# Kernel optimization log

Hardware: AMD Instinct MI355X
Metric: run time of the kernel (lower is better)

The kernel has to match this reference:

```python
"""Bidirectional hybrid encoder block with parallel head groups (Hymba-style).

Each layer computes:
  1. RMSNorm -> ONE combined input projection whose columns are split among
     (a) a dilated sliding-window attention group (8 heads x 64, rotary, LongNet
         mixture of (window, dilation) = (128,1),(512,4),(2048,16), centred,
         per-pattern outputs merged by their softmax denominators), and
     (b) a bidirectional RG-LRU group (512 channels in 8 blocks: centred width-4
         depthwise conv, forward and backward RG-LRU scans with separate gates /
         decays, summed, then multiplied by a GeLU gate branch).
     Group outputs are concatenated and sent through ONE output projection; residual add.
  2. RMSNorm -> 4-head cross-attention into 256 memory tokens; residual add.
  3. RMSNorm -> squared-ReLU MLP (4 * D_MODEL hidden); residual add.
A final RMSNorm follows the stack.

Inputs: x (BATCH, SEQ, D_MODEL) f32, mem (BATCH, 256, D_MODEL) f32,
positions (BATCH, SEQ) int32, per-layer parameters stacked on a leading DEPTH axis.
Output: (BATCH, SEQ, D_MODEL).
"""
import jax, jax.numpy as jnp
from jax import lax

D_MODEL = 1024
BATCH = 4
SEQ = 4096
DEPTH = 1

N_ATTN_HEADS = 8
HEAD_DIM = 64
ATTN_WIDTH = N_ATTN_HEADS * HEAD_DIM
N_RG_BLOCKS = 8
RG_WIDTH = 512
RG_BLOCK = RG_WIDTH // N_RG_BLOCKS
MIX_WIDTH = ATTN_WIDTH + RG_WIDTH
IN_COLS = 3 * ATTN_WIDTH + 2 * RG_WIDTH
DILATED_PATTERNS = ((128, 1), (512, 4), (2048, 16))
BAND_BLOCK = 64
ROPE_THETA = 10000.0
CONV_WIDTH = 4
CONV_PAD_LEFT = 2
CONV_PAD_RIGHT = 1
RG_C = 8.0
N_MEM = 256
N_CROSS_HEADS = 4
CROSS_HEAD_DIM = 128
CROSS_WIDTH = N_CROSS_HEADS * CROSS_HEAD_DIM
D_FF = 4 * D_MODEL
NORM_EPS = 1e-6
NEG_BIG = -1e30


def rmsnorm(x, g):
    xf = x.astype(jnp.float32)
    return xf * lax.rsqrt(jnp.mean(xf * xf, axis=-1, keepdims=True) + NORM_EPS) * g.astype(jnp.float32)


def rope(t, positions):
    half = t.shape[-1] // 2
    inv_freq = ROPE_THETA ** (-jnp.arange(half, dtype=jnp.float32) / half)
    ang = positions.astype(jnp.float32)[..., None] * inv_freq
    cos = jnp.cos(ang)[:, :, None, :]
    sin = jnp.sin(ang)[:, :, None, :]
    t1, t2 = t[..., :half], t[..., half:]
    return jnp.concatenate([t1 * cos - t2 * sin, t1 * sin + t2 * cos], axis=-1)


def banded_window_attention(q, k, v, radius):
    """Centred sliding-window softmax attention |i - j| <= radius over the last-but-one axis.
    q, k, v: (..., L, Dh). Returns normalised output (..., L, Dh) and log-sum-exp (..., L).
    Queries are grouped in blocks of BAND_BLOCK; each block sees its own and both neighbouring key blocks."""
    L, dh = q.shape[-2], q.shape[-1]
    blk = BAND_BLOCK
    nb = -(-L // blk)
    Lp = nb * blk
    lead = q.shape[:-2]
    nlead = len(lead)
    qb = jnp.pad(q, [(0, 0)] * nlead + [(0, Lp - L), (0, 0)]).reshape(*lead, nb, blk, dh)
    pad_both = [(0, 0)] * nlead + [(blk, Lp - L + blk), (0, 0)]
    kb = jnp.pad(k, pad_both).reshape(*lead, nb + 2, blk, dh)
    vb = jnp.pad(v, pad_both).reshape(*lead, nb + 2, blk, dh)
    kn = jnp.concatenate([kb[..., :-2, :, :], kb[..., 1:-1, :, :], kb[..., 2:, :, :]], axis=-2)
    vn = jnp.concatenate([vb[..., :-2, :, :], vb[..., 1:-1, :, :], vb[..., 2:, :, :]], axis=-2)
    s = jnp.einsum('...nqd,...nkd->...nqk', qb, kn) * (dh ** -0.5)
    qpos = jnp.arange(nb)[:, None] * blk + jnp.arange(blk)[None, :]
    kpos = (jnp.arange(nb)[:, None] - 1) * blk + jnp.arange(3 * blk)[None, :]
    dist = qpos[:, :, None] - kpos[:, None, :]
    valid = (jnp.abs(dist) <= radius) & (kpos[:, None, :] >= 0) & (kpos[:, None, :] < L)
    s = jnp.where(valid, s, NEG_BIG)
    m = jnp.max(s, axis=-1, keepdims=True)
    p = jnp.exp(s - m)
    denom = jnp.sum(p, axis=-1, keepdims=True)
    o = jnp.einsum('...nqk,...nkd->...nqd', p, vn) / denom
    lse = (m + jnp.log(denom))[..., 0]
    o = o.reshape(*lead, Lp, dh)[..., :L, :]
    lse = lse.reshape(*lead, Lp)[..., :L]
    return o, lse


def dilated_mixture_attention(q, k, v):
    """LongNet mixture of dilated centred windows. q, k, v: (B, S, H, Dh) float32.
    For dilation d, query t attends to t + j*d, |j*d| <= window/2; keys are gathered by
    stride (split into d residue classes, each a dense subsequence of length S/d)."""
    B, S, H, dh = q.shape
    outs, lses = [], []
    for window, dil in DILATED_PATTERNS:
        L = S // dil

        def to_classes(t):
            return t.reshape(B, L, dil, H, dh).transpose(0, 2, 3, 1, 4)

        o, lse = banded_window_attention(to_classes(q), to_classes(k), to_classes(v), window // (2 * dil))
        outs.append(o.transpose(0, 3, 1, 2, 4).reshape(B, S, H, dh))
        lses.append(lse.transpose(0, 3, 1, 2).reshape(B, S, H))
    w = jax.nn.softmax(jnp.stack(lses, axis=0), axis=0)
    return jnp.sum(w[..., None] * jnp.stack(outs, axis=0), axis=0)


def centred_depthwise_conv(u, w, b):
    out = lax.conv_general_dilated(
        u, w[:, None, :].astype(u.dtype), window_strides=(1,),
        padding=[(CONV_PAD_LEFT, CONV_PAD_RIGHT)],
        dimension_numbers=('NWC', 'WIO', 'NWC'),
        feature_group_count=u.shape[-1])
    return out + b


def _linear_recurrence_combine(c1, c2):
    a1, b1 = c1
    a2, b2 = c2
    return a1 * a2, a2 * b1 + b2


def bidirectional_rglru(u, a_w, a_b, x_w, x_b, lam):
    """u: (B, S, RG_WIDTH). a_w, x_w: (2, G, blk, blk); a_b, x_b: (2, G, blk); lam: (2, RG_WIDTH).
    Direction 0 scans forward, direction 1 backward; results summed."""
    B, S, _ = u.shape
    ug = u.reshape(B, S, N_RG_BLOCKS, RG_BLOCK)
    r = jax.nn.sigmoid(jnp.einsum('bsgi,zgij->zbsgj', ug, a_w) + a_b[:, None, None]).reshape(2, B, S, RG_WIDTH)
    i = jax.nn.sigmoid(jnp.einsum('bsgi,zgij->zbsgj', ug, x_w) + x_b[:, None, None]).reshape(2, B, S, RG_WIDTH)
    log_a = -RG_C * r * jax.nn.softplus(-lam.astype(jnp.float32))[:, None, None, :]
    a = jnp.exp(log_a)
    b = jnp.sqrt(-jnp.expm1(2.0 * log_a)) * (i * u[None])
    _, h_f = lax.associative_scan(_linear_recurrence_combine, (a[0], b[0]), axis=1)
    _, h_b = lax.associative_scan(_linear_recurrence_combine, (a[1], b[1]), axis=1, reverse=True)
    return h_f + h_b


def memory_cross_attention(xn, memn, wq, wk, wv, wo):
    B, S, _ = xn.shape
    M = memn.shape[1]
    q = (xn @ wq).reshape(B, S, N_CROSS_HEADS, CROSS_HEAD_DIM)
    k = (memn @ wk).reshape(B, M, N_CROSS_HEADS, CROSS_HEAD_DIM)
    v = (memn @ wv).reshape(B, M, N_CROSS_HEADS, CROSS_HEAD_DIM)
    s = jnp.einsum('bshd,bmhd->bhsm', q, k) * (CROSS_HEAD_DIM ** -0.5)
    p = jax.nn.softmax(s, axis=-1)
    o = jnp.einsum('bhsm,bmhd->bshd', p, v).reshape(B, S, CROSS_WIDTH)
    return o @ wo


def setup_inputs(seed: int = 0) -> dict:
    key = jax.random.key(seed)
    ks = jax.random.split(key, 24)
    f32 = jnp.float32

    def nrm(k, shape, scale):
        return jax.random.normal(k, shape, f32) * scale

    def gain(k, shape):
        return 1.0 + 0.05 * jax.random.normal(k, shape, f32)

    lam_u = jax.random.uniform(ks[11], (DEPTH, 2, RG_WIDTH), f32, minval=0.9, maxval=0.999)
    a0 = lam_u ** (1.0 / RG_C)
    rg_lambda = jnp.log(a0) - jnp.log1p(-a0)
    return {
        "x": nrm(ks[0], (BATCH, SEQ, D_MODEL), 1.0),
        "mem": nrm(ks[1], (BATCH, N_MEM, D_MODEL), 1.0),
        "positions": jnp.broadcast_to(jnp.arange(SEQ, dtype=jnp.int32), (BATCH, SEQ)),
        "norm_mix_g": gain(ks[2], (DEPTH, D_MODEL)),
        "w_in": nrm(ks[3], (DEPTH, D_MODEL, IN_COLS), D_MODEL ** -0.5),
        "conv_w": nrm(ks[4], (DEPTH, CONV_WIDTH, RG_WIDTH), CONV_WIDTH ** -0.5),
        "conv_b": nrm(ks[5], (DEPTH, RG_WIDTH), 0.01),
        "rg_a_w": nrm(ks[6], (DEPTH, 2, N_RG_BLOCKS, RG_BLOCK, RG_BLOCK), RG_BLOCK ** -0.5),
        "rg_a_b": nrm(ks[7], (DEPTH, 2, N_RG_BLOCKS, RG_BLOCK), 0.01),
        "rg_x_w": nrm(ks[8], (DEPTH, 2, N_RG_BLOCKS, RG_BLOCK, RG_BLOCK), RG_BLOCK ** -0.5),
        "rg_x_b": nrm(ks[9], (DEPTH, 2, N_RG_BLOCKS, RG_BLOCK), 0.01),
        "rg_lambda": rg_lambda,
        "w_out": nrm(ks[10], (DEPTH, MIX_WIDTH, D_MODEL), MIX_WIDTH ** -0.5),
        "norm_cross_g": gain(ks[12], (DEPTH, D_MODEL)),
        "norm_mem_g": gain(ks[13], (DEPTH, D_MODEL)),
        "w_cq": nrm(ks[14], (DEPTH, D_MODEL, CROSS_WIDTH), D_MODEL ** -0.5),
        "w_ck": nrm(ks[15], (DEPTH, D_MODEL, CROSS_WIDTH), D_MODEL ** -0.5),
        "w_cv": nrm(ks[16], (DEPTH, D_MODEL, CROSS_WIDTH), D_MODEL ** -0.5),
        "w_co": nrm(ks[17], (DEPTH, CROSS_WIDTH, D_MODEL), CROSS_WIDTH ** -0.5),
        "norm_mlp_g": gain(ks[18], (DEPTH, D_MODEL)),
        "w_mlp_in": nrm(ks[19], (DEPTH, D_MODEL, D_FF), D_MODEL ** -0.5),
        "w_mlp_out": nrm(ks[20], (DEPTH, D_FF, D_MODEL), D_FF ** -0.5),
        "norm_final_g": gain(ks[21], (D_MODEL,)),
    }


def reference(x, mem, positions, norm_mix_g, w_in, conv_w, conv_b, rg_a_w, rg_a_b, rg_x_w, rg_x_b,
              rg_lambda, w_out, norm_cross_g, norm_mem_g, w_cq, w_ck, w_cv, w_co,
              norm_mlp_g, w_mlp_in, w_mlp_out, norm_final_g):
    B, S, _ = x.shape
    h = x.astype(jnp.float32)
    memf = mem.astype(jnp.float32)
    for l in range(DEPTH):
        xn = rmsnorm(h, norm_mix_g[l])
        proj = xn @ w_in[l]
        q, k, v, u, y = jnp.split(proj, [ATTN_WIDTH, 2 * ATTN_WIDTH, 3 * ATTN_WIDTH,
                                         3 * ATTN_WIDTH + RG_WIDTH], axis=-1)
        q = rope(q.reshape(B, S, N_ATTN_HEADS, HEAD_DIM), positions)
        k = rope(k.reshape(B, S, N_ATTN_HEADS, HEAD_DIM), positions)
        v = v.reshape(B, S, N_ATTN_HEADS, HEAD_DIM)
        attn = dilated_mixture_attention(q, k, v).reshape(B, S, ATTN_WIDTH)
        uc = centred_depthwise_conv(u, conv_w[l], conv_b[l])
        rec = bidirectional_rglru(uc, rg_a_w[l], rg_a_b[l], rg_x_w[l], rg_x_b[l], rg_lambda[l]) * jax.nn.gelu(y)
        h = h + jnp.concatenate([attn, rec], axis=-1) @ w_out[l]
        h = h + memory_cross_attention(rmsnorm(h, norm_cross_g[l]), rmsnorm(memf, norm_mem_g[l]),
                                       w_cq[l], w_ck[l], w_cv[l], w_co[l])
        hid = jnp.square(jax.nn.relu(rmsnorm(h, norm_mlp_g[l]) @ w_mlp_in[l]))
        h = h + hid @ w_mlp_out[l]
    return rmsnorm(h, norm_final_g).astype(x.dtype)
```

## Files before the change

kernel.hip:

```cpp
#include <hip/hip_runtime.h>
#include <cstdio>
#include <cstdint>
#include <cmath>

constexpr int NB = 4, SEQ = 4096, DM = 1024, NT = NB * SEQ, FF = 4096, NMEM = 256;
constexpr float NORM_EPS = 1e-6f;
constexpr float QSCALE = 0.125f * 1.4426950408889634f;
constexpr float CSCALE = 0.08838834764831845f * 1.4426950408889634f;

namespace pg8 {
#define PG8_LAS __attribute__((address_space(3)))
typedef unsigned short bf16_t;
typedef short bf16x8 __attribute__((ext_vector_type(8)));
typedef float f32x4 __attribute__((ext_vector_type(4)));
typedef float f32x2 __attribute__((ext_vector_type(2)));
typedef unsigned u32x4 __attribute__((ext_vector_type(4)));
typedef unsigned u32x2 __attribute__((ext_vector_type(2)));
constexpr int BM = 256, BK = 64, HALF = 128, HTB = HALF * BK * 2  , STAGE_BYTES = 8 * HTB, NXCD = 8, WGM = 8;

__host__ __device__ __forceinline__ int lds_byte(int r, int c) { const int st = (r >> 4) * 2 + (c >> 5), rr = r & 15, cc = c & 31, ob = rr * 64 + cc * 2; return st * 1024 + (ob ^ (((ob >> 9) & 1) << 5)); }
__host__ __device__ __forceinline__ void stage_rc(int b, int& R, int& C) { const int st = b / 1024, sb = b % 1024, swz = sb ^ (((sb >> 9) & 1) << 5); R = (st >> 1) * 16 + swz / 64; C = (st & 1) * 32 + (swz % 64) / 2; }
__host__ __device__ __forceinline__ int perm32(int rho) { const int n = rho >> 4, i = rho & 15; return 8 * (i >> 2) + 4 * n + (i & 3); }
__host__ __device__ __forceinline__ int perm_id(int R) { return R; }
__host__ __device__ __forceinline__ int perm_std(int R) { return (R & ~31) + perm32(R & 31); }
// ... 277 lines not shown
            PG8_WAIT_V(6); PG8_BAR; PG8_MMA(1, 1, At, B1); PG8_BAR;
            }
        }
        if constexpr (ALIGN_EPI) { if (wr == 0) PG8_BAR; }
        if constexpr (!Epi::AFTER_DRAIN) { E(acc, cur, wr, wc, fr, fq); S.done(cur); }
        if (!has_next) break;
#pragma unroll
        for (int a = 0; a < 2; ++a)
#pragma unroll
            for (int b = 0; b < 2; ++b)
#pragma unroll
                for (int m = 0; m < 4; ++m)
#pragma unroll
                    for (int n = 0; n < 2; ++n) acc[a][b][m][n] = (f32x4){0.f, 0.f, 0.f, 0.f};
        cur = nxt; cA = nA; cB = nB; ++ui;
        if constexpr (ALIGN_EPI) { if (wr == 1) PG8_BAR; }
    }
    PG8_WAIT_V(0);
    if constexpr (!ALIGN_EPI) { if (wr == 0) PG8_BAR; }
    PG8_BAR;
    if constexpr (Epi::AFTER_DRAIN) { E.fused(acc, cur, wr, wc, fr, fq, lds, wid, lane); S.done(cur); }
#undef PG8_BASEA
#undef PG8_BASEB
#undef PG8_SA
#undef PG8_SB
#undef PG8_STAGE
#undef PG8_LDA
#undef PG8_LDB
#undef PG8_MMA
#undef PG8_WAIT_V
#undef PG8_WAIT_L
#undef PG8_BAR
#undef PG8_SCHED
}
}

constexpr int NWAVES = 8;
#ifndef MK_N_LAUNCHES
#define MK_N_LAUNCHES 1
#endif
constexpr int N_PHASES = 10;
constexpr int N_LAUNCHES = MK_N_LAUNCHES;

constexpr size_t MiB = 1u << 20, KiB = 1u << 10;
constexpr size_t WS_CTL = 0, CTL_ZERO_BYTES = 32 * KiB;
constexpr size_t WS_RS0 = 1 * MiB, WS_RSM = 1 * MiB + 64 * KiB;
constexpr size_t WS_SSQ1 = 2 * MiB, WS_SSQ2 = 3 * MiB;
constexpr size_t WS_SUMM = 4 * MiB;
constexpr size_t WS_TAB = 6 * MiB;
constexpr size_t WS_WIN = 10 * MiB, WS_WCKV = 15 * MiB;
constexpr size_t WS_WOUT = 17 * MiB, WS_WCQN = 19 * MiB, WS_WCO = 20 * MiB;
constexpr size_t WS_WMI = 21 * MiB, WS_WMO = 29 * MiB;
constexpr size_t WS_BTS = 37 * MiB, WS_BTO = 45 * MiB;
constexpr size_t WS_KVM = 53 * MiB, WS_RGW = 55 * MiB;
constexpr size_t WS_XB = 56 * MiB, WS_MEMB = 88 * MiB;
constexpr size_t WS_MIX = 90 * MiB;
constexpr size_t WS_Q = 122 * MiB, WS_K = 138 * MiB, WS_V = 154 * MiB, WS_U = 170 * MiB, WS_G = 186 * MiB;
constexpr size_t WS_OP = 202 * MiB;
constexpr size_t WS_HID = 122 * MiB;
constexpr size_t WS_LSE = 250 * MiB;
constexpr size_t WS_END = 252 * MiB;
static_assert(WS_WIN + (size_t)2560 * 1024 * 2 == WS_WCKV && WS_XB + (size_t)NT * 1024 * 2 == WS_MEMB && WS_HID + (size_t)NT * FF * 2 == WS_LSE, "d_ws map");
constexpr int CW_BAR = 4096;

constexpr int RING_OFF = 0, RING_BYTES = 131072;
constexpr int SCRATCH_BYTES = 139264;
constexpr int LDSCTL_OFF = SCRATCH_BYTES, MISC_OFF = LDSCTL_OFF + 320;
constexpr int LDS_BYTES = SCRATCH_BYTES + 1024;
static_assert(MISC_OFF + 128 <= LDS_BYTES, "LDS map");

#define GAS __attribute__((address_space(1)))
#define LAS __attribute__((address_space(3)))
typedef unsigned short bf16;
typedef unsigned v4u __attribute__((ext_vector_type(4)));
typedef float f32x4 __attribute__((ext_vector_type(4)));
typedef GAS unsigned gu32;
#define RLX_AGENT __ATOMIC_RELAXED, __HIP_MEMORY_SCOPE_AGENT
#define LDS_WAIT() asm volatile("s_waitcnt lgkmcnt(0)" ::: "memory")
#define VM_WAIT() asm volatile("s_waitcnt vmcnt(0)" ::: "memory")
__device__ __forceinline__ unsigned f2bf(float f) { unsigned u = __builtin_bit_cast(unsigned, f); return (u + 0x7fffu + ((u >> 16) & 1u)) >> 16; }
__device__ __forceinline__ unsigned pk2(float lo, float hi) { return f2bf(lo) | (f2bf(hi) << 16); }
__device__ __forceinline__ float bf2f(unsigned short b) { return __builtin_bit_cast(float, (unsigned)b << 16); }
__device__ __forceinline__ float bflo(unsigned w) { return __builtin_bit_cast(float, w << 16); }
__device__ __forceinline__ float bfhi(unsigned w) { return __builtin_bit_cast(float, w & 0xffff0000u); }

#define XB_TMO      128
#define XB_XCNT(j)  (256  + 64 * (j))
#define XB_XSUB(j)  (1280 + 64 * (j))
#define XB_XGEN(j)  (2304 + 64 * (j))
#define XB_TOP      3328
#define XB_TOPGEN   3392
#define XCD_BAR_WORDS 3456
#define XB_SPIN_CAP (1u << 18)

__device__ __forceinline__ unsigned xb_ld(unsigned* p)              { return __hip_atomic_load(p, __ATOMIC_RELAXED, __HIP_MEMORY_SCOPE_AGENT); }
__device__ __forceinline__ unsigned xb_add(unsigned* p, unsigned v) { return __hip_atomic_fetch_add(p, v, __ATOMIC_RELAXED, __HIP_MEMORY_SCOPE_AGENT); }
__device__ __forceinline__ unsigned xb_xcc_id() { return (unsigned)__builtin_amdgcn_s_getreg((3 << 11) | 20) & 0xFu; }
#define XB_SPIN(cond, bar) do { unsigned _sp = 0; while (cond) { __builtin_amdgcn_s_sleep(1); \
    if ((++_sp & 255u) == 0u) { if (xb_ld(&(bar)[XB_TMO])) break; if (_sp > XB_SPIN_CAP) { atomicAdd(&(bar)[XB_TMO], 1u); break; } } } } while (0)

struct XcdBarrier {
    unsigned* bar; unsigned x;
    volatile LAS unsigned* st;
};
__device__ __forceinline__ XcdBarrier xcd_barrier_post(unsigned* bar, volatile LAS unsigned* st, bool tid0) {
    XcdBarrier b; b.bar = bar; b.x = xb_xcc_id(); b.st = st;
    if (tid0) (void)xb_add(&bar[XB_XCNT(b.x)], 1u);
// ... 60 lines not shown
}
__device__ __forceinline__ float wave_max(float v) {
#pragma unroll
    for (int o = 1; o < 64; o <<= 1) v = fmaxf(v, __shfl_xor(v, o));
    return v;
}

__device__ __forceinline__ void p0_transpose_item(const float* W, const float* gain, int K, int N, bf16* WT, int row_off, LAS float* scr, int item, int lane) {
    const int nblk = N / 32, kb = item / nblk, nb = item % nblk, k0 = 64 * kb, n0 = 32 * nb;
#pragma unroll 8
    for (int i = 0; i < 32; ++i) { const int kk = 2 * i + (lane >> 5); const float gv = gain ? gain[k0 + kk] : 1.f; scr[kk * 33 + (lane & 31)] = W[(size_t)(k0 + kk) * N + n0 + (lane & 31)] * gv; }
    LDS_WAIT(); asm volatile("" ::: "memory");
    const int c = lane & 7;
#pragma unroll
    for (int j = 0; j < 4; ++j) { const int n = (lane >> 3) + 8 * j; const LAS float* s = scr + (8 * c) * 33 + n;
        v4u o; o.x = pk2(s[0 * 33], s[1 * 33]); o.y = pk2(s[2 * 33], s[3 * 33]); o.z = pk2(s[4 * 33], s[5 * 33]); o.w = pk2(s[6 * 33], s[7 * 33]);
        *(GAS v4u*)(WT + (size_t)(row_off + n0 + n) * K + k0 + 8 * c) = o; }
    LDS_WAIT(); asm volatile("" ::: "memory");
}
__device__ __forceinline__ void row_to_bf16_rs(int lane, const float* xrow, bf16* orow, float* rs) {
    const GAS f32x4* xr = (const GAS f32x4*)xrow + lane;
    f32x4 v[4]; float s = 0.f;
#pragma unroll
    for (int j = 0; j < 4; ++j) { v[j] = xr[64 * j]; s += (v[j].x * v[j].x + v[j].y * v[j].y) + (v[j].z * v[j].z + v[j].w * v[j].w); }
    s = wave_sum(s);
    if (lane == 0) *rs = 1.0f / sqrtf(s * (1.f / DM) + NORM_EPS);
    GAS unsigned long long* o8 = (GAS unsigned long long*)orow + lane;
#pragma unroll
    for (int j = 0; j < 4; ++j) o8[64 * j] = (unsigned long long)pk2(v[j].x, v[j].y) | ((unsigned long long)pk2(v[j].z, v[j].w) << 32);
}
__device__ __forceinline__ void p0_prologue(Frame& F) {
    LAS float* scr = (LAS float*)(F.lds + RING_OFF + F.wave * 16384);
    const int gw = F.vcu * NWAVES + F.wave, NGW = F.G * NWAVES, lane = F.lane;
    bf16* WIN = wsp<bf16>(F, WS_WIN); bf16* WCKV = wsp<bf16>(F, WS_WCKV); bf16* WOUT = wsp<bf16>(F, WS_WOUT); bf16* WCO = wsp<bf16>(F, WS_WCO);
    bf16* WMI = wsp<bf16>(F, WS_WMI); bf16* WMO = wsp<bf16>(F, WS_WMO);
    constexpr int I_IN = 16 * 80, I_CK = 16 * 16, I_OUT = 16 * 32, I_CO = 8 * 32, I_MI = 16 * 128, I_MO = 64 * 32;
    constexpr int NITEMS = I_IN + 2 * I_CK + I_OUT + I_CO + I_MI + I_MO;
    for (int it = gw; it < NITEMS; it += NGW) {
        int r = it;
        if (r < I_MI) { p0_transpose_item(F.w_mi, F.g_mlp, DM, FF, WMI, 0, scr, r, lane); continue; } r -= I_MI;
        if (r < I_MO) { p0_transpose_item(F.w_mo, nullptr, FF, DM, WMO, 0, scr, r, lane); continue; } r -= I_MO;
        if (r < I_IN) { p0_transpose_item(F.w_in, F.g_mix, DM, 2560, WIN, 0, scr, r, lane); continue; } r -= I_IN;
        if (r < I_CK) { p0_transpose_item(F.w_ck, F.g_mem, DM, 512, WCKV, 0, scr, r, lane); continue; } r -= I_CK;
        if (r < I_CK) { p0_transpose_item(F.w_cv, F.g_mem, DM, 512, WCKV, 512, scr, r, lane); continue; } r -= I_CK;
        if (r < I_OUT) { p0_transpose_item(F.w_out, nullptr, DM, DM, WOUT, 0, scr, r, lane); continue; } r -= I_OUT;
        p0_transpose_item(F.w_co, nullptr, 512, DM, WCO, 0, scr, r, lane);
    }
    { bf16* WCQN = wsp<bf16>(F, WS_WCQN); const int gt = gw * 64 + lane, NGT = NGW * 64;
      for (int i = gt; i < 1024 * 512 / 4; i += NGT) { const int k = i >> 7; const f32x4 v = ((const GAS f32x4*)F.w_cq)[i]; const float g = F.g_cross[k];
          ((GAS unsigned long long*)WCQN)[i] = (unsigned long long)pk2(v.x * g, v.y * g) | ((unsigned long long)pk2(v.z * g, v.w * g) << 32); } }
    { bf16* RGW = wsp<bf16>(F, WS_RGW); const int gt = gw * 64 + lane, NGT = NGW * 64;
      for (int i = gt; i < 2 * 2 * 8 * 64 * 64; i += NGT) { const int ii = i & 63, jo = (i >> 6) & 63, gg = (i >> 12) & 7, dir = (i >> 15) & 1, ty = i >> 16; const float* W = ty ? F.x_w : F.a_w;
          RGW[i] = (bf16)f2bf(W[((size_t)(dir * 8 + gg) * 64 + ii) * 64 + jo]); } }
    { float* TAB = wsp<float>(F, WS_TAB); const int gt = gw * 64 + lane, NGT = NGW * 64;
      for (int i = gt; i < NT * 32; i += NGT) { const int tok = i >> 5, d = i & 31; const float inv = powf(10000.f, -(float)d / 32.f); const float ang = (float)F.pos[tok] * inv;
          float sn, cs; sincosf(ang, &sn, &cs); ((float2*)TAB)[i] = make_float2(cs, sn); } }
    bf16* XB = wsp<bf16>(F, WS_XB); bf16* MEMB = wsp<bf16>(F, WS_MEMB); float* RS0 = wsp<float>(F, WS_RS0); float* RSM = wsp<float>(F, WS_RSM);
    for (int m = gw; m < NT; m += NGW) row_to_bf16_rs(lane, F.x + (size_t)m * DM, XB + (size_t)m * DM, RS0 + m);
    for (int m = gw; m < NB * NMEM; m += NGW) row_to_bf16_rs(lane, F.mem + (size_t)m * DM, MEMB + (size_t)m * DM, RSM + m);
}

__device__ __forceinline__ float dot128_bf16(const bf16* a, const bf16* b) {
    float acc = 0.f;
#pragma unroll 4
    for (int c = 0; c < 16; ++c) { const v4u x = ((const GAS v4u*)a)[c], y = ((const GAS v4u*)b)[c];
        acc += bflo(x.x) * bflo(y.x) + bfhi(x.x) * bfhi(y.x) + bflo(x.y) * bflo(y.y) + bfhi(x.y) * bfhi(y.y) + bflo(x.z) * bflo(y.z) + bfhi(x.z) * bfhi(y.z) + bflo(x.w) * bflo(y.w) + bfhi(x.w) * bfhi(y.w); }
    return acc;
}
typedef short xw_bf16x8 __attribute__((ext_vector_type(8)));
typedef float xw_f32x16 __attribute__((ext_vector_type(16)));
__device__ __forceinline__ void xw_tile(const bf16* X, int ldx, const bf16* Y, int ldy, bf16* OUT, int ldo, float scale, int lane) {
    const int r32 = lane & 31, hi = lane >> 5;
    xw_f32x16 acc[2][2];
#pragma unroll
    for (int ci = 0; ci < 2; ++ci)
#pragma unroll
        for (int ri = 0; ri < 2; ++ri) acc[ci][ri] = (xw_f32x16){};
    const bf16* yp = Y + r32 * ldy + 8 * hi; const bf16* xp = X + r32 * ldx + 8 * hi;
#pragma unroll 2
    for (int s = 0; s < 8; ++s) {
        xw_bf16x8 ya[2], xb[2];
#pragma unroll
        for (int i = 0; i < 2; ++i) { ya[i] = *(const GAS xw_bf16x8*)(yp + 32 * i * ldy + 16 * s); xb[i] = *(const GAS xw_bf16x8*)(xp + 32 * i * ldx + 16 * s); }
#pragma unroll
        for (int ci = 0; ci < 2; ++ci)
#pragma unroll
            for (int ri = 0; ri < 2; ++ri) acc[ci][ri] = __builtin_amdgcn_mfma_f32_32x32x16_bf16(ya[ci], xb[ri], acc[ci][ri], 0, 0, 0);
    }
#pragma unroll
    for (int ci = 0; ci < 2; ++ci)
#pragma unroll
        for (int ri = 0; ri < 2; ++ri)
#pragma unroll
            for (int rq = 0; rq < 4; ++rq) {
                const int c = 32 * ci + 8 * rq + 4 * hi, r = 32 * ri + r32;
                const unsigned lo = pg8::cvt_pk_bf16(acc[ci][ri][4 * rq] * scale, acc[ci][ri][4 * rq + 1] * scale), hh = pg8::cvt_pk_bf16(acc[ci][ri][4 * rq + 2] * scale, acc[ci][ri][4 * rq + 3] * scale);
                *(GAS unsigned long long*)(OUT + (size_t)r * ldo + c) = (unsigned long long)lo | ((unsigned long long)hh << 32);
            }
}
__device__ __forceinline__ void p2_cross_weights(Frame& F) {
    const bf16* KVM = wsp<bf16>(F, WS_KVM); const bf16* WCQN = wsp<bf16>(F, WS_WCQN); const bf16* WCO = wsp<bf16>(F, WS_WCO);
    bf16* BTS = wsp<bf16>(F, WS_BTS); bf16* BTO = wsp<bf16>(F, WS_BTO);
    const int gw = F.vcu * NWAVES + F.wave, NGW = F.G * NWAVES;
    for (int u = gw; u < 2048; u += NGW) {
        int lane = F.lane; asm volatile("" : "+v"(lane));
        const int t = u & 1023, bh = t >> 6, b = bh >> 2, h = bh & 3, q = t & 63;
// ... 192 lines not shown
    const float la = -8.f * r * sp;
    a = expf(la);
    bb = sqrtf(-expm1f(2.f * la)) * (ig * ucv);
}
__device__ __forceinline__ void p2_rg1_simple(Frame& F) {
    const bf16* U = wsp<bf16>(F, WS_U); float* SUMM = wsp<float>(F, WS_SUMM);
    const int gw = F.vcu * NWAVES + F.wave, NGW = F.G * NWAVES, lane = F.lane;
    for (int u = gw; u < NB * 64 * 2 * 8; u += NGW) {
        const int g = u & 7, dir = (u >> 3) & 1, j = (u >> 4) & 63, b = u >> 10, ch = g * 64 + lane;
        float cw[4];
_Pragma("unroll") for (int k = 0; k < 4; ++k) cw[k] = F.conv_w[k * 512 + ch];
        const float cb = F.conv_b[ch], ab = F.a_b[dir * 512 + ch], xb = F.x_b[dir * 512 + ch], sp = log1pf(expf(-F.lam[dir * 512 + ch]));
        const float* aw = F.a_w + (size_t)(dir * 8 + g) * 4096; const float* xw = F.x_w + (size_t)(dir * 8 + g) * 4096;
        float A = 1.f, H = 0.f;
        for (int i = 0; i < 64; ++i) {
            const int tt = j * 64 + (dir == 0 ? i : 63 - i);
            const float ucv = rg_conv_at(U, cw, cb, b, tt, ch);
            float a, bb; rg_gate(ucv, aw, xw, ab, xb, sp, lane, a, bb);
            H = a * H + bb; A *= a;
        }
        float* o = SUMM + ((((size_t)b * 64 + j) * 2 + dir) * 512 + ch) * 2; o[0] = A; o[1] = H;
    }
}
__device__ __forceinline__ void p3_rg2_simple(Frame& F) {
    const bf16* U = wsp<bf16>(F, WS_U); const bf16* G = wsp<bf16>(F, WS_G); const float* SUMM = wsp<float>(F, WS_SUMM); float* HF = wsp<float>(F, WS_Q);     bf16* MIX = wsp<bf16>(F, WS_MIX);
    const int gw = F.vcu * NWAVES + F.wave, NGW = F.G * NWAVES, lane = F.lane;
    for (int u = gw; u < NB * 64 * 8; u += NGW) {
        const int g = u & 7, j = (u >> 3) & 63, b = u >> 9, ch = g * 64 + lane;
        float cw[4];
_Pragma("unroll") for (int k = 0; k < 4; ++k) cw[k] = F.conv_w[k * 512 + ch];
        const float cb = F.conv_b[ch];
#pragma unroll
        for (int dir = 0; dir < 2; ++dir) {
            const float ab = F.a_b[dir * 512 + ch], xb = F.x_b[dir * 512 + ch], sp = log1pf(expf(-F.lam[dir * 512 + ch]));
            const float* aw = F.a_w + (size_t)(dir * 8 + g) * 4096; const float* xw = F.x_w + (size_t)(dir * 8 + g) * 4096;
            float hc = 0.f;
            if (dir == 0) { for (int q = 0; q < j; ++q) { const float* s = SUMM + ((((size_t)b * 64 + q) * 2 + 0) * 512 + ch) * 2; hc = s[0] * hc + s[1]; } }
            else { for (int q = 63; q > j; --q) { const float* s = SUMM + ((((size_t)b * 64 + q) * 2 + 1) * 512 + ch) * 2; hc = s[0] * hc + s[1]; } }
            for (int i = 0; i < 64; ++i) {
                const int tt = j * 64 + (dir == 0 ? i : 63 - i);
                const float ucv = rg_conv_at(U, cw, cb, b, tt, ch);
                float a, bb; rg_gate(ucv, aw, xw, ab, xb, sp, lane, a, bb);
                hc = a * hc + bb;
                const size_t tok = (size_t)b * SEQ + tt;
                if (dir == 0) HF[tok * 512 + ch] = hc;
                else MIX[tok * 1024 + 512 + ch] = (bf16)f2bf((HF[tok * 512 + ch] + hc) * bf2f(G[tok * 512 + ch]));
            }
        }
    }
}

typedef float f32x4_t __attribute__((ext_vector_type(4)));
__device__ __forceinline__ float bf16_elem(const v4u& v, int e) { const unsigned w = (e >> 1) == 0 ? v.x : (e >> 1) == 1 ? v.y : (e >> 1) == 2 ? v.z : v.w; return (e & 1) ? bfhi(w) : bflo(w); }
template <int PASS> __device__ __forceinline__ void rg_wave(Frame& F, int lane, int b, int g, int j, LAS unsigned char* wl) {
    const int fr = lane & 15, fq = lane >> 4;
    const bf16* U = wsp<bf16>(F, WS_U); const bf16* RGW = wsp<bf16>(F, WS_RGW);
    {
        const int c = lane & 7, tg = lane >> 3, chb = 64 * g + 8 * c, t0 = j * 64 + 8 * tg;
        f32x4_t cw[4][2], cb[2];
#pragma unroll
        for (int k = 0; k < 4; ++k) { cw[k][0] = *(const GAS f32x4_t*)(F.conv_w + k * 512 + chb); cw[k][1] = *(const GAS f32x4_t*)(F.conv_w + k * 512 + chb + 4); }
        cb[0] = *(const GAS f32x4_t*)(F.conv_b + chb); cb[1] = *(const GAS f32x4_t*)(F.conv_b + chb + 4);
        v4u rows[11]; const bf16* Ub = U + (size_t)b * SEQ * 512;
#pragma unroll
        for (int i = 0; i < 11; ++i) { const int tt = t0 - 2 + i; const bool ok = tt >= 0 && tt < SEQ;
            rows[i] = ok ? *(const GAS v4u*)(Ub + ((ok ? tt : 0) * 512 + chb)) : (v4u){0u, 0u, 0u, 0u}; }
#pragma unroll
        for (int k = 0; k < 8; ++k) {
            float o[8];
#pragma unroll
            for (int e = 0; e < 8; ++e) { float acc = cb[e >> 2][e & 3];
#pragma unroll
                for (int d = 0; d < 4; ++d) acc += cw[d][e >> 2][e & 3] * bf16_elem(rows[k + d], e);
                o[e] = acc; }
            const v4u pk = {pk2(o[0], o[1]), pk2(o[2], o[3]), pk2(o[4], o[5]), pk2(o[6], o[7])};
            const int row = 8 * tg + k;
            *(LAS v4u*)(wl + row * 128 + ((c ^ ((row >> 1) & 7)) << 4)) = pk;
        }
    }
    if (PASS == 2) {
        const bf16* Gb = wsp<bf16>(F, WS_G) + ((size_t)b * SEQ + j * 64) * 512 + 64 * g;
#pragma unroll
        for (int k = 0; k < 8; ++k) { const int item = lane + 64 * k, row = item >> 3, c = item & 7;
            const v4u v = *(const GAS v4u*)(Gb + (row * 512 + 8 * c));
            *(LAS v4u*)(wl + 8192 + row * 128 + ((c ^ ((row >> 1) & 7)) << 4)) = v; }
    }
    LDS_WAIT();
    float c0 = 0.f, c1 = 0.f;
    if (PASS == 2) {
        const float2* S2 = (const float2*)wsp<float>(F, WS_SUMM);
        const int chm = 64 * g + 16 * fq + fr;
#pragma unroll 8
        for (int q = 0; q < j; ++q) { const float2 s = S2[((size_t)(b * 64 + q) * 2 + 0) * 512 + chm]; c0 = s.x * c0 + s.y; }
#pragma unroll 8
        for (int q = 63; q > j; --q) { const float2 s = S2[((size_t)(b * 64 + q) * 2 + 1) * 512 + chm]; c1 = s.x * c1 + s.y; }
    }
#pragma unroll 1
    for (int np = 0; np < 2; ++np) {
        float hf[4][2][4];
#pragma unroll
        for (int dir = 0; dir < 2; ++dir) {
            float ab[2], xb[2], c8[2], carry[2], At[2], Ht[2];
#pragma unroll
            for (int n = 0; n < 2; ++n) { const int ch = dir * 512 + 64 * g + 32 * np + 16 * n + fr; ab[n] = F.a_b[ch]; xb[n] = F.x_b[ch]; c8[n] = -8.f * 1.4426950408889634f * log1pf(expf(-F.lam[ch]));
                At[n] = 1.f; Ht[n] = 0.f; carry[n] = __shfl(dir == 0 ? c0 : c1, 16 * (2 * np + n) + fr); }
            bf16x8_t wf[2][2][2];
#pragma unroll
            for (int ty = 0; ty < 2; ++ty)
#pragma unroll
                for (int n = 0; n < 2; ++n)
#pragma unroll
                    for (int ks = 0; ks < 2; ++ks) wf[ty][n][ks] = *(const GAS bf16x8_t*)(RGW + ((size_t)((ty * 2 + dir) * 8 + g) * 64 + 32 * np + 16 * n + fr) * 64 + 32 * ks + 8 * fq);
#pragma unroll
            for (int mi = 0; mi < 4; ++mi) {
                const int m = dir == 0 ? mi : 3 - mi;
                bf16x8_t af[2];
#pragma unroll
                for (int ks = 0; ks < 2; ++ks) { const int row = 16 * m + fr; af[ks] = *(const LAS bf16x8_t*)(wl + row * 128 + (((fq + 4 * ks) ^ ((row >> 1) & 7)) << 4)); }
                f32x4_t acc[2][2];
#pragma unroll
                for (int ty = 0; ty < 2; ++ty)
#pragma unroll
                    for (int n = 0; n < 2; ++n) { f32x4_t a = {0.f, 0.f, 0.f, 0.f};
#pragma unroll
                        for (int ks = 0; ks < 2; ++ks) a = __builtin_amdgcn_mfma_f32_16x16x32_bf16(af[ks], wf[ty][n][ks], a, 0, 0, 0);
                        acc[ty][n] = a; }
#pragma unroll
                for (int n = 0; n < 2; ++n) {
                    const int chl = 32 * np + 16 * n + fr;
                    float av[4], bv[4];
#pragma unroll
                    for (int e = 0; e < 4; ++e) {
                        const int row = 16 * m + 4 * fq + e;
                        const float ucv = bf2f(*(const LAS unsigned short*)(wl + row * 128 + (((chl >> 3) ^ ((row >> 1) & 7)) << 4) + (chl & 7) * 2));
                        const float r = __builtin_amdgcn_rcpf(1.f + __builtin_amdgcn_exp2f(-1.4426950408889634f * (acc[0][n][e] + ab[n])));
                        const float ig = __builtin_amdgcn_rcpf(1.f + __builtin_amdgcn_exp2f(-1.4426950408889634f * (acc[1][n][e] + xb[n])));
                        const float la2 = c8[n] * r;
                        const float a = __builtin_amdgcn_exp2f(la2);
                        const float x2 = 2.f * 0.6931471805599453f * la2;
                        const float poly = x2 * (1.f + x2 * (0.5f + x2 * (0.16666667f + x2 * (0.041666668f + x2 * (0.0083333338f + x2 * 0.0013888889f)))));
                        const float em = x2 > -0.25f ? poly : a * a - 1.f;
                        av[e] = a; bv[e] = __builtin_amdgcn_sqrtf(-em) * (ig * ucv);
                    }
                    float Ai = 1.f, Hi = 0.f;
#pragma unroll
                    for (int ee = 0; ee < 4; ++ee) { const int e = dir == 0 ? ee : 3 - ee; Hi = av[e] * Hi + bv[e]; Ai *= av[e]; }
                    const int s1 = (dir == 0 ? lane - 16 : lane + 16) & 63, s2 = (dir == 0 ? lane - 32 : lane + 32) & 63;
                    const bool has1 = dir == 0 ? fq >= 1 : fq <= 2, has2 = dir == 0 ? fq >= 2 : fq <= 1;
                    { const float Ap = __shfl(Ai, s1), Hp = __shfl(Hi, s1); if (has1) { Hi = Ai * Hp + Hi; Ai = Ap * Ai; } }
                    { const float Ap = __shfl(Ai, s2), Hp = __shfl(Hi, s2); if (has2) { Hi = Ai * Hp + Hi; Ai = Ap * Ai; } }
                    const int lt = dir == 0 ? 48 + fr : fr;
                    const float Atot = __shfl(Ai, lt), Htot = __shfl(Hi, lt);
                    if (PASS == 1) { Ht[n] = Atot * Ht[n] + Htot; At[n] *= Atot; }
                    else {
                        float Aex = __shfl(Ai, s1), Hex = __shfl(Hi, s1);
                        if (!has1) { Aex = 1.f; Hex = 0.f; }
                        float h = Aex * carry[n] + Hex;
#pragma unroll
                        for (int ee = 0; ee < 4; ++ee) { const int e = dir == 0 ? ee : 3 - ee; h = av[e] * h + bv[e];
                            if (dir == 0) hf[m][n][e] = h;
                            else {
                                const int row = 16 * m + 4 * fq + e;
                                LAS unsigned short* gp = (LAS unsigned short*)(wl + 8192 + row * 128 + (((chl >> 3) ^ ((row >> 1) & 7)) << 4) + (chl & 7) * 2);
                                *gp = (unsigned short)f2bf((hf[m][n][e] + h) * bf2f(*gp));
                            } }
                        carry[n] = Atot * carry[n] + Htot;
                    }
                }
            }
            if (PASS == 1 && fq == 0) {
                float2* S2 = (float2*)wsp<float>(F, WS_SUMM);
#pragma unroll
                for (int n = 0; n < 2; ++n) S2[((size_t)(b * 64 + j) * 2 + dir) * 512 + 64 * g + 32 * np + 16 * n + fr] = make_float2(At[n], Ht[n]);
            }
        }
    }
    if (PASS == 2) {
        LDS_WAIT();
        bf16* Mb = wsp<bf16>(F, WS_MIX) + ((size_t)b * SEQ + j * 64) * 1024 + 512 + 64 * g;
        int l2 = lane; asm volatile("" : "+v"(l2));
#pragma unroll
        for (int k = 0; k < 8; ++k) { const int item = l2 + 64 * k, row = item >> 3, c = item & 7;
            const v4u v = *(const LAS v4u*)(wl + 8192 + row * 128 + ((c ^ ((row >> 1) & 7)) << 4));
            *(GAS v4u*)(Mb + (row * 1024 + 8 * c)) = v; }
    }
}
template <int PASS> __device__ __forceinline__ void rg_phase(Frame& F) {
    const int gw = F.vcu * NWAVES + F.wave, NGW = F.G * NWAVES;
    LAS unsigned char* wl = F.lds + F.wave * 16384;
    for (int u = gw; u < NB * 8 * 64; u += NGW) { int lane = F.lane; asm volatile("" : "+v"(lane));
        rg_wave<PASS>(F, lane, u >> 9, (u >> 6) & 7, u & 63, wl); LDS_WAIT(); }
}
__device__ __forceinline__ void p9_final(Frame& F, float* dst) {
    const int gw = F.vcu * NWAVES + F.wave, NGW = F.G * NWAVES, lane = F.lane;
    for (int m = gw; m < NT; m += NGW) {
        GAS f32x4* p = (GAS f32x4*)(F.out + (size_t)m * DM) + lane; GAS f32x4* q = (GAS f32x4*)(dst + (size_t)m * DM) + lane;
        f32x4 v[4]; float s = 0.f;
#pragma unroll
        for (int j = 0; j < 4; ++j) { v[j] = p[64 * j]; s += (v[j].x * v[j].x + v[j].y * v[j].y) + (v[j].z * v[j].z + v[j].w * v[j].w); }
        s = wave_sum(s);
        const float r = 1.0f / sqrtf(s * (1.f / DM) + NORM_EPS);
#pragma unroll
        for (int j = 0; j < 4; ++j) { const f32x4 gg = ((const GAS f32x4*)F.g_fin)[lane + 64 * j]; q[64 * j] = v[j] * r * gg; }
    }
}

struct Args { const void* in[23]; float* out; unsigned char* ws; int ph_lo, ph_hi; };
static_assert(sizeof(Args) == 23 * 8 + 8 + 8 + 8, "Args has no padding");

__global__ void __launch_bounds__(NWAVES * 64, 2) mk_fwd(Args args) {
    extern __shared__ __attribute__((aligned(16))) unsigned char lds[];
    Frame F;
    F.lds = (LAS unsigned char*)lds;
    F.MISC = (volatile LAS unsigned*)(F.lds + MISC_OFF);
    F.wave = __builtin_amdgcn_readfirstlane((int)threadIdx.x >> 6);
    F.lane = (int)__builtin_amdgcn_mbcnt_hi(~0u, __builtin_amdgcn_mbcnt_lo(~0u, 0u)); F.tid = F.wave * 64 + F.lane;
    F.G = gridDim.x; { const int bx = blockIdx.x; F.vcu = (F.G % 8 == 0) ? (bx % 8) * (F.G / 8) + bx / 8 : bx; }
    F.ws = args.ws; F.ctl = (gu32*)(args.ws + WS_CTL);
    F.x = (const float*)args.in[0]; F.mem = (const float*)args.in[1]; F.pos = (const int*)args.in[2]; F.out = args.out;
    F.g_mix = (const float*)args.in[3]; F.w_in = (const float*)args.in[4]; F.conv_w = (const float*)args.in[5]; F.conv_b = (const float*)args.in[6];
    F.a_w = (const float*)args.in[7]; F.a_b = (const float*)args.in[8]; F.x_w = (const float*)args.in[9]; F.x_b = (const float*)args.in[10]; F.lam = (const float*)args.in[11];
    F.w_out = (const float*)args.in[12]; F.g_cross = (const float*)args.in[13]; F.g_mem = (const float*)args.in[14]; F.w_cq = (const float*)args.in[15]; F.w_ck = (const float*)args.in[16];
    F.w_cv = (const float*)args.in[17]; F.w_co = (const float*)args.in[18]; F.g_mlp = (const float*)args.in[19]; F.w_mi = (const float*)args.in[20]; F.w_mo = (const float*)args.in[21]; F.g_fin = (const float*)args.in[22];
    for (int u = F.tid; u < (LDS_BYTES - LDSCTL_OFF) / 4; u += NWAVES * 64) ((LAS unsigned*)(F.lds + LDSCTL_OFF))[u] = 0u;
    __syncthreads();
    XcdBarrier bar; bar.bar = (unsigned*)(F.ctl + CW_BAR); bar.x = 0; bar.st = nullptr;
    if (N_LAUNCHES == 1) bar = xcd_barrier_post((unsigned*)(F.ctl + CW_BAR), F.MISC + 8, F.tid == 0);
#ifndef PROBE_BARS
#define PROBE_BARS 1
#endif
#define GRID_BAR() do { if (N_LAUNCHES == 1) { for (int nb_ = 0; nb_ < PROBE_BARS; ++nb_) xcd_barrier(bar, F.wave == 0 && F.lane == 0); } } while (0)
    const int lo = args.ph_lo, hi = args.ph_hi;
#ifndef PROBE_DUP
#define PROBE_DUP -1
#endif
#define REP(k) for (int rep_##k = 0; rep_##k < ((k) == PROBE_DUP ? 2 : 1) && ({ asm volatile("" : "+v"(F.lane)); true; }); ++rep_##k)
#define IN(k) (lo <= (k) && (k) < hi)
#define BOTH(k) (IN(k) && IN((k) + 1))
    using namespace pg8;
    bf16_t* XB = wsp<bf16_t>(F, WS_XB); bf16_t* MIXB = wsp<bf16_t>(F, WS_MIX);
    float* SSQ1 = wsp<float>(F, WS_SSQ1); float* SSQ2 = wsp<float>(F, WS_SSQ2);

    if (IN(0)) { REP(0) p0_prologue(F); if (BOTH(0)) GRID_BAR(); }
    if (IN(1)) {
// ... 80 lines not shown
```

Measured before the change: 814.9 us.

## Restructure RG-LRU phase into per-workgroup chunk ownership with LDS-shared weights and carries

The RG-LRU scan phase now assigns each workgroup a fixed (batch, block, 8-chunk) slice, with one chunk per wave, instead of striding waves over all chunks. Gate weights are staged once per workgroup into LDS. Cross-chunk carries are built from LDS-shared per-wave chunk summaries, so each wave no longer rescans up to 64 global summaries. Gate biases and decay constants are precomputed into a small table in the prep phase. The gate branch is now read straight into registers and the output is written directly to global memory, skipping the LDS round trip, but this adds a workgroup barrier and assumes at least 256 workgroups exist.

```diff
diff --git a/kernel.hip b/kernel.hip
--- a/kernel.hip
+++ b/kernel.hip
@@ -353,7 +353,7 @@
 constexpr size_t WS_WOUT = 17 * MiB, WS_WCQN = 19 * MiB, WS_WCO = 20 * MiB;
 constexpr size_t WS_WMI = 21 * MiB, WS_WMO = 29 * MiB;
 constexpr size_t WS_BTS = 37 * MiB, WS_BTO = 45 * MiB;
-constexpr size_t WS_KVM = 53 * MiB, WS_RGW = 55 * MiB;
+constexpr size_t WS_KVM = 53 * MiB, WS_RGW = 55 * MiB, WS_RGC = 55 * MiB + 512 * KiB;
 constexpr size_t WS_XB = 56 * MiB, WS_MEMB = 88 * MiB;
 constexpr size_t WS_MIX = 90 * MiB;
 constexpr size_t WS_Q = 122 * MiB, WS_K = 138 * MiB, WS_V = 154 * MiB, WS_U = 170 * MiB, WS_G = 186 * MiB;
@@ -520,6 +520,7 @@
     { bf16* RGW = wsp<bf16>(F, WS_RGW); const int gt = gw * 64 + lane, NGT = NGW * 64;
       for (int i = gt; i < 2 * 2 * 8 * 64 * 64; i += NGT) { const int ii = i & 63, jo = (i >> 6) & 63, gg = (i >> 12) & 7, dir = (i >> 15) & 1, ty = i >> 16; const float* W = ty ? F.x_w : F.a_w;
           RGW[i] = (bf16)f2bf(W[((size_t)(dir * 8 + gg) * 64 + ii) * 64 + jo]); } }
+    { float* RGC = wsp<float>(F, WS_RGC); const int gt = gw * 64 + lane; if (gt < 1024) { ((f32x4*)RGC)[gt] = (f32x4){F.a_b[gt], F.x_b[gt], -8.f * 1.4426950408889634f * log1pf(expf(-F.lam[gt])), 0.f}; } }
     { float* TAB = wsp<float>(F, WS_TAB); const int gt = gw * 64 + lane, NGT = NGW * 64;
       for (int i = gt; i < NT * 32; i += NGT) { const int tok = i >> 5, d = i & 31; const float inv = powf(10000.f, -(float)d / 32.f); const float ang = (float)F.pos[tok] * inv;
           float sn, cs; sincosf(ang, &sn, &cs); ((float2*)TAB)[i] = make_float2(cs, sn); } }
@@ -818,19 +819,35 @@
 
 typedef float f32x4_t __attribute__((ext_vector_type(4)));
 __device__ __forceinline__ float bf16_elem(const v4u& v, int e) { const unsigned w = (e >> 1) == 0 ? v.x : (e >> 1) == 1 ? v.y : (e >> 1) == 2 ? v.z : v.w; return (e & 1) ? bfhi(w) : bflo(w); }
-template <int PASS> __device__ __forceinline__ void rg_wave(Frame& F, int lane, int b, int g, int j, LAS unsigned char* wl) {
-    const int fr = lane & 15, fq = lane >> 4;
+constexpr int RG_W_OFF = 65536, RG_CX_OFF = 98304;
+static_assert(RG_CX_OFF + 16384 <= SCRATCH_BYTES, "RG LDS map");
+typedef float f32x2_t __attribute__((ext_vector_type(2)));
+template <int PASS> __device__ __forceinline__ void rg_phase(Frame& F) {
+    if (F.vcu >= 256) return;
+    int lane = F.lane; asm volatile("" : "+v"(lane));
+    const int c = F.vcu & 7, g = (F.vcu >> 3) & 7, b = F.vcu >> 6, w = F.wave, j = 8 * c + w, fr = lane & 15, fq = lane >> 4, tid = w * 64 + lane;
+    LAS unsigned char* lds = F.lds; LAS unsigned char* wl = lds + w * 8192;
     const bf16* U = wsp<bf16>(F, WS_U); const bf16* RGW = wsp<bf16>(F, WS_RGW);
+    v4u wreg[4];
+#pragma unroll
+    for (int k = 0; k < 4; ++k) { const int idx = tid + 512 * k, mat = idx >> 9, r = (idx >> 3) & 63, cc = idx & 7; wreg[k] = *(const GAS v4u*)(RGW + ((mat * 8 + g) * 64 + r) * 64 + cc * 8); }
+    f32x2_t sm[2][8];
+    if (PASS == 2) {
+        const GAS f32x2_t* S2 = (const GAS f32x2_t*)wsp<float>(F, WS_SUMM) + ((size_t)(b * 64 + 8 * w) * 2) * 512 + 64 * g + lane;
+#pragma unroll
+        for (int q = 0; q < 8; ++q) { sm[0][q] = S2[(q * 2 + 0) * 512]; sm[1][q] = S2[(q * 2 + 1) * 512]; }
+    }
     {
-        const int c = lane & 7, tg = lane >> 3, chb = 64 * g + 8 * c, t0 = j * 64 + 8 * tg;
+        const int cc = lane & 7, tg = lane >> 3, chb = 64 * g + 8 * cc, t0 = j * 64 + 8 * tg;
         f32x4_t cw[4][2], cb[2];
 #pragma unroll
         for (int k = 0; k < 4; ++k) { cw[k][0] = *(const GAS f32x4_t*)(F.conv_w + k * 512 + chb); cw[k][1] = *(const GAS f32x4_t*)(F.conv_w + k * 512 + chb + 4); }
         cb[0] = *(const GAS f32x4_t*)(F.conv_b + chb); cb[1] = *(const GAS f32x4_t*)(F.conv_b + chb + 4);
         v4u rows[11]; const bf16* Ub = U + (size_t)b * SEQ * 512;
 #pragma unroll
-        for (int i = 0; i < 11; ++i) { const int tt = t0 - 2 + i; const bool ok = tt >= 0 && tt < SEQ;
-            rows[i] = ok ? *(const GAS v4u*)(Ub + ((ok ? tt : 0) * 512 + chb)) : (v4u){0u, 0u, 0u, 0u}; }
+        for (int i = 0; i < 11; ++i) { const int tt = t0 - 2 + i; const int tc = tt < 0 ? 0 : (tt >= SEQ ? SEQ - 1 : tt); rows[i] = *(const GAS v4u*)(Ub + (tc * 512 + chb)); }
+#pragma unroll
+        for (int i = 0; i < 11; ++i) { const int tt = t0 - 2 + i; if (tt < 0 || tt >= SEQ) rows[i] = (v4u){0u, 0u, 0u, 0u}; }
 #pragma unroll
         for (int k = 0; k < 8; ++k) {
             float o[8];
@@ -841,42 +858,67 @@
                 o[e] = acc; }
             const v4u pk = {pk2(o[0], o[1]), pk2(o[2], o[3]), pk2(o[4], o[5]), pk2(o[6], o[7])};
             const int row = 8 * tg + k;
-            *(LAS v4u*)(wl + row * 128 + ((c ^ ((row >> 1) & 7)) << 4)) = pk;
-        }
-    }
+            *(LAS v4u*)(wl + row * 128 + ((cc ^ ((row >> 1) & 7)) << 4)) = pk;
+        }
+    }
+#pragma unroll
+    for (int k = 0; k < 4; ++k) { const int idx = tid + 512 * k, mat = idx >> 9, r = (idx >> 3) & 63, cc = idx & 7; *(LAS v4u*)(lds + RG_W_OFF + mat * 8192 + r * 128 + ((cc ^ ((r >> 1) & 7)) << 4)) = wreg[k]; }
+    LAS f32x2_t* CT = (LAS f32x2_t*)(lds + RG_CX_OFF);
+    LAS f32x2_t* CR = (LAS f32x2_t*)(lds + RG_CX_OFF + 8192);
     if (PASS == 2) {
-        const bf16* Gb = wsp<bf16>(F, WS_G) + ((size_t)b * SEQ + j * 64) * 512 + 64 * g;
-#pragma unroll
-        for (int k = 0; k < 8; ++k) { const int item = lane + 64 * k, row = item >> 3, c = item & 7;
-            const v4u v = *(const GAS v4u*)(Gb + (row * 512 + 8 * c));
-            *(LAS v4u*)(wl + 8192 + row * 128 + ((c ^ ((row >> 1) & 7)) << 4)) = v; }
-    }
-    LDS_WAIT();
+        float A0 = 1.f, H0 = 0.f, A1 = 1.f, H1 = 0.f;
+#pragma unroll
+        for (int q = 0; q < 8; ++q) { H0 = sm[0][q].x * H0 + sm[0][q].y; A0 *= sm[0][q].x; }
+#pragma unroll
+        for (int q = 7; q >= 0; --q) { H1 = sm[1][q].x * H1 + sm[1][q].y; A1 *= sm[1][q].x; }
+        CT[(w * 2 + 0) * 64 + lane] = (f32x2_t){A0, H0}; CT[(w * 2 + 1) * 64 + lane] = (f32x2_t){A1, H1};
+        if (w == c) {
+#pragma unroll
+            for (int q = 0; q < 8; ++q) { CR[(q * 2 + 0) * 64 + lane] = sm[0][q]; CR[(q * 2 + 1) * 64 + lane] = sm[1][q]; }
+        }
+    }
+    __syncthreads();
     float c0 = 0.f, c1 = 0.f;
     if (PASS == 2) {
-        const float2* S2 = (const float2*)wsp<float>(F, WS_SUMM);
-        const int chm = 64 * g + 16 * fq + fr;
-#pragma unroll 8
-        for (int q = 0; q < j; ++q) { const float2 s = S2[((size_t)(b * 64 + q) * 2 + 0) * 512 + chm]; c0 = s.x * c0 + s.y; }
-#pragma unroll 8
-        for (int q = 63; q > j; --q) { const float2 s = S2[((size_t)(b * 64 + q) * 2 + 1) * 512 + chm]; c1 = s.x * c1 + s.y; }
-    }
+        for (int cc = 0; cc < c; ++cc) { const f32x2_t s = CT[(cc * 2 + 0) * 64 + lane]; c0 = s.x * c0 + s.y; }
+        for (int q = 0; q < w; ++q) { const f32x2_t s = CR[(q * 2 + 0) * 64 + lane]; c0 = s.x * c0 + s.y; }
+        for (int cc = 7; cc > c; --cc) { const f32x2_t s = CT[(cc * 2 + 1) * 64 + lane]; c1 = s.x * c1 + s.y; }
+        for (int q = 7; q > w; --q) { const f32x2_t s = CR[(q * 2 + 1) * 64 + lane]; c1 = s.x * c1 + s.y; }
+    }
+    const f32x4_t* RGC = (const f32x4_t*)wsp<float>(F, WS_RGC);
+    const bf16* Gb = wsp<bf16>(F, WS_G) + ((size_t)b * SEQ + j * 64) * 512 + 64 * g;
+    bf16* Mb = wsp<bf16>(F, WS_MIX) + ((size_t)b * SEQ + j * 64) * 1024 + 512 + 64 * g;
 #pragma unroll 1
     for (int np = 0; np < 2; ++np) {
+        int lane_np = lane; asm volatile("" : "+v"(lane_np));
+        const int lane = lane_np, fr = lane & 15, fq = lane >> 4;
+        f32x4_t bt[2][2];
+#pragma unroll
+        for (int dir = 0; dir < 2; ++dir)
+#pragma unroll
+            for (int n = 0; n < 2; ++n) bt[dir][n] = RGC[dir * 512 + 64 * g + 32 * np + 16 * n + fr];
+        float gv[4][2][4];
+        if (PASS == 2) {
+#pragma unroll
+            for (int m = 0; m < 4; ++m)
+#pragma unroll
+                for (int n = 0; n < 2; ++n)
+#pragma unroll
+                    for (int e = 0; e < 4; ++e) gv[m][n][e] = bf2f(*(const GAS unsigned short*)(Gb + ((16 * m + 4 * fq + e) * 512 + 32 * np + 16 * n + fr)));
+        }
         float hf[4][2][4];
 #pragma unroll
         for (int dir = 0; dir < 2; ++dir) {
-            float ab[2], xb[2], c8[2], carry[2], At[2], Ht[2];
-#pragma unroll
-            for (int n = 0; n < 2; ++n) { const int ch = dir * 512 + 64 * g + 32 * np + 16 * n + fr; ab[n] = F.a_b[ch]; xb[n] = F.x_b[ch]; c8[n] = -8.f * 1.4426950408889634f * log1pf(expf(-F.lam[ch]));
-                At[n] = 1.f; Ht[n] = 0.f; carry[n] = __shfl(dir == 0 ? c0 : c1, 16 * (2 * np + n) + fr); }
+            float carry[2], At[2], Ht[2];
+#pragma unroll
+            for (int n = 0; n < 2; ++n) { At[n] = 1.f; Ht[n] = 0.f; carry[n] = __shfl(dir == 0 ? c0 : c1, 16 * (2 * np + n) + fr); }
             bf16x8_t wf[2][2][2];
 #pragma unroll
             for (int ty = 0; ty < 2; ++ty)
 #pragma unroll
                 for (int n = 0; n < 2; ++n)
 #pragma unroll
-                    for (int ks = 0; ks < 2; ++ks) wf[ty][n][ks] = *(const GAS bf16x8_t*)(RGW + ((size_t)((ty * 2 + dir) * 8 + g) * 64 + 32 * np + 16 * n + fr) * 64 + 32 * ks + 8 * fq);
+                    for (int ks = 0; ks < 2; ++ks) { const int row = 32 * np + 16 * n + fr; wf[ty][n][ks] = *(const LAS bf16x8_t*)(lds + RG_W_OFF + (ty * 2 + dir) * 8192 + row * 128 + (((fq + 4 * ks) ^ ((row >> 1) & 7)) << 4)); }
 #pragma unroll
             for (int mi = 0; mi < 4; ++mi) {
                 const int m = dir == 0 ? mi : 3 - mi;
@@ -899,9 +941,9 @@
                     for (int e = 0; e < 4; ++e) {
                         const int row = 16 * m + 4 * fq + e;
                         const float ucv = bf2f(*(const LAS unsigned short*)(wl + row * 128 + (((chl >> 3) ^ ((row >> 1) & 7)) << 4) + (chl & 7) * 2));
-                        const float r = __builtin_amdgcn_rcpf(1.f + __builtin_amdgcn_exp2f(-1.4426950408889634f * (acc[0][n][e] + ab[n])));
-                        const float ig = __builtin_amdgcn_rcpf(1.f + __builtin_amdgcn_exp2f(-1.4426950408889634f * (acc[1][n][e] + xb[n])));
-                        const float la2 = c8[n] * r;
+                        const float r = __builtin_amdgcn_rcpf(1.f + __builtin_amdgcn_exp2f(-1.4426950408889634f * (acc[0][n][e] + bt[dir][n][0])));
+                        const float ig = __builtin_amdgcn_rcpf(1.f + __builtin_amdgcn_exp2f(-1.4426950408889634f * (acc[1][n][e] + bt[dir][n][1])));
+                        const float la2 = bt[dir][n][2] * r;
                         const float a = __builtin_amdgcn_exp2f(la2);
                         const float x2 = 2.f * 0.6931471805599453f * la2;
                         const float poly = x2 * (1.f + x2 * (0.5f + x2 * (0.16666667f + x2 * (0.041666668f + x2 * (0.0083333338f + x2 * 0.0013888889f)))));
@@ -925,11 +967,7 @@
 #pragma unroll
                         for (int ee = 0; ee < 4; ++ee) { const int e = dir == 0 ? ee : 3 - ee; h = av[e] * h + bv[e];
                             if (dir == 0) hf[m][n][e] = h;
-                            else {
-                                const int row = 16 * m + 4 * fq + e;
-                                LAS unsigned short* gp = (LAS unsigned short*)(wl + 8192 + row * 128 + (((chl >> 3) ^ ((row >> 1) & 7)) << 4) + (chl & 7) * 2);
-                                *gp = (unsigned short)f2bf((hf[m][n][e] + h) * bf2f(*gp));
-                            } }
+                            else *(GAS unsigned short*)(Mb + ((16 * m + 4 * fq + e) * 1024 + chl)) = (unsigned short)f2bf((hf[m][n][e] + h) * gv[m][n][e]); }
                         carry[n] = Atot * carry[n] + Htot;
                     }
                 }
@@ -941,21 +979,7 @@
             }
         }
     }
-    if (PASS == 2) {
-        LDS_WAIT();
-        bf16* Mb = wsp<bf16>(F, WS_MIX) + ((size_t)b * SEQ + j * 64) * 1024 + 512 + 64 * g;
-        int l2 = lane; asm volatile("" : "+v"(l2));
-#pragma unroll
-        for (int k = 0; k < 8; ++k) { const int item = l2 + 64 * k, row = item >> 3, c = item & 7;
-            const v4u v = *(const LAS v4u*)(wl + 8192 + row * 128 + ((c ^ ((row >> 1) & 7)) << 4));
-            *(GAS v4u*)(Mb + (row * 1024 + 8 * c)) = v; }
-    }
-}
-template <int PASS> __device__ __forceinline__ void rg_phase(Frame& F) {
-    const int gw = F.vcu * NWAVES + F.wave, NGW = F.G * NWAVES;
-    LAS unsigned char* wl = F.lds + F.wave * 16384;
-    for (int u = gw; u < NB * 8 * 64; u += NGW) { int lane = F.lane; asm volatile("" : "+v"(lane));
-        rg_wave<PASS>(F, lane, u >> 9, (u >> 6) & 7, u & 63, wl); LDS_WAIT(); }
+    __syncthreads();
 }
 __device__ __forceinline__ void p9_final(Frame& F, float* dst) {
     const int gw = F.vcu * NWAVES + F.wave, NGW = F.G * NWAVES, lane = F.lane;
```

Result: faster. 798.6 us (-2.0%).
